# Kernel tuning notes

Measured on AMD Instinct MI355X. Metric: run time of the kernel, lower is better.

Reference implementation:

```python
"""Hybrid diffusion / flow-matching backbone: 4 interleaved post-norm (DeepNorm) layers over latent tokens with an un-noised context prefix.

Inputs:  x (BATCH, SEQ, D_MODEL) noisy latent tokens (flattened grid, row = t // GRID_W, col = t % GRID_W)
         c (BATCH, D_MODEL) per-sample conditioning vector
         ctx (BATCH, CTX_LEN, D_MODEL) context tokens, c_ctx (D_MODEL,) learned context modulation vector
         plus all per-layer parameters.
Output:  latent stream (BATCH, SEQ, D_MODEL).
Layer i uses token mixer (i mod 2): 0 = chunked gMLP spatial-gating unit, 1 = bidirectional multi-scale retention
(chunkwise recurrent form); every layer is followed by a squared-ReLU MLP. Each sub-layer: h = x*(1+scale)+shift,
x <- LayerNorm(alpha*x + gate*f(h)).
"""
import jax
import jax.numpy as jnp
from jax import lax

D_MODEL = 1024
BATCH = 32
SEQ = 2048
DEPTH = 4

GRID_W = 64
CTX_LEN = 256
N_MIXERS = 2
CHUNK_A = 128
D_A = 2 * D_MODEL
GROUPS_A = 8
RET_HEADS = 4
RET_DK = D_MODEL // RET_HEADS
RET_DV = 2 * RET_DK
RET_CHUNK = 128
QK_W = RET_HEADS * RET_DK
V_W = RET_HEADS * RET_DV
B_IN_W = 2 * QK_W + 3 * V_W
ROPE_BASE = 10000.0
D_FF = 4 * D_MODEL
LN_EPS = 1e-5
DN_ALPHA = (2 * DEPTH) ** 0.25
DN_BETA = (8 * DEPTH) ** -0.25
N_A_LAYERS = (DEPTH + 1) // 2
N_B_LAYERS = DEPTH // 2


def _layernorm(x, g, b):
    x32 = x.astype(jnp.float32)
    mu = jnp.mean(x32, -1, keepdims=True)
    var = jnp.mean(jnp.square(x32 - mu), -1, keepdims=True)
    return ((x32 - mu) * lax.rsqrt(var + LN_EPS)).astype(x.dtype) * g + b


def _headnorm(y):
    mu = jnp.mean(y, -1, keepdims=True)
    var = jnp.mean(jnp.square(y - mu), -1, keepdims=True)
    return (y - mu) * lax.rsqrt(var + LN_EPS)


def _sq_relu_mlp(h, w1, w2):
    return jnp.square(jax.nn.relu(h @ w1)) @ w2


def _chunk_gmlp(h, w_in, b_in, ln_g, ln_b, w_s, b_s, w_out):
    bn, L, _ = h.shape
    z = jax.nn.gelu(h @ w_in + b_in, approximate=False)
    u, v = z[..., :D_A], z[..., D_A:]
    v = _layernorm(v, ln_g, ln_b)
    v = v.reshape(bn, L // CHUNK_A, CHUNK_A, GROUPS_A, D_A // GROUPS_A)
    s = jnp.einsum('gij,bnjgc->bnigc', w_s, v) + b_s.T[:, :, None]
    return (u * s.reshape(bn, L, D_A)) @ w_out


def _rope_2d_tables(L, dtype):
    t = jnp.arange(L)
    row = (t // GRID_W).astype(jnp.float32)
    col = (t % GRID_W).astype(jnp.float32)
    n_freq = RET_DK // 4
    inv = ROPE_BASE ** (-jnp.arange(n_freq, dtype=jnp.float32) / n_freq)
    ang = jnp.concatenate([row[:, None] * inv, col[:, None] * inv], -1)
    return jnp.cos(ang).astype(dtype), jnp.sin(ang).astype(dtype)


def _rope(t, cos, sin):
    half = t.shape[-1] // 2
    t1, t2 = t[..., :half], t[..., half:]
    cs, sn = cos[None, :, None, :], sin[None, :, None, :]
    return jnp.concatenate([t1 * cs - t2 * sn, t1 * sn + t2 * cs], -1)


def _retention_scan(q, k, v, log_gamma, s0):
    '''Chunkwise-recurrent retention in one direction.
    q, k: (B, L, H, Dk); v: (B, L, H, Dv); log_gamma: (H,) float32; s0: (B, H, Dk, Dv) float32.
    Returns outputs (B, L, H, Dv) float32 and final state (B, H, Dk, Dv).'''
    bn, L, H, _ = q.shape
    dv = v.shape[-1]
    C = RET_CHUNK
    n = L // C
    pos = jnp.arange(C, dtype=jnp.float32)
    diff = pos[:, None] - pos[None, :]
    decay_in = jnp.where(diff[None] >= 0, jnp.exp(log_gamma[:, None, None] * jnp.maximum(diff, 0.0)[None]), 0.0)
    xi = jnp.exp(log_gamma[None, :] * (pos[:, None] + 1.0))
    zeta = jnp.exp(log_gamma[None, :] * (C - 1.0 - pos[:, None]))
    gamma_c = jnp.exp(log_gamma * C)

    def to_chunks(t):
        return t.astype(jnp.float32).reshape(bn, n, C, H, t.shape[-1]).swapaxes(0, 1)

    def step(S, qkv):
        qc, kc, vc = qkv
        scores = jnp.einsum('bihd,bjhd->bhij', qc, kc) * decay_in[None]
        intra = jnp.einsum('bhij,bjhe->bihe', scores, vc)
        inter = jnp.einsum('bihd,bhde->bihe', qc, S) * xi[None, :, :, None]
        S = S * gamma_c[None, :, None, None] + jnp.einsum('bjhd,bjhe->bhde', kc * zeta[None, :, :, None], vc)
        return S, intra + inter

    S, out = lax.scan(step, s0, (to_chunks(q), to_chunks(k), to_chunks(v)))
    return out.swapaxes(0, 1).reshape(bn, L, H, dv), S


def _retention_out(o_f, o_b, g_f, g_b, w_out):
    y = _headnorm(o_f) * jax.nn.silu(g_f.astype(jnp.float32)) + _headnorm(o_b) * jax.nn.silu(g_b.astype(jnp.float32))
    bn, L = y.shape[:2]
    return y.reshape(bn, L, V_W).astype(w_out.dtype) @ w_out


def _split_heads(p, bn, L):
    q = p[..., :QK_W].reshape(bn, L, RET_HEADS, RET_DK)
    k = p[..., QK_W:2 * QK_W].reshape(bn, L, RET_HEADS, RET_DK) * (RET_DK ** -0.5)
    v = p[..., 2 * QK_W:2 * QK_W + V_W].reshape(bn, L, RET_HEADS, RET_DV)
    return q, k, v


def _gates(p, bn, L):
    o = 2 * QK_W + V_W
    g_f = p[..., o:o + V_W].reshape(bn, L, RET_HEADS, RET_DV)
    g_b = p[..., o + V_W:o + 2 * V_W].reshape(bn, L, RET_HEADS, RET_DV)
    return g_f, g_b


def _retention_mixer(h_l, h_c, w_in, decay_p, w_out, need_ctx_out):
    bn, L, _ = h_l.shape
    lc = h_c.shape[1]
    log_gamma = jnp.log1p(-jnp.exp(decay_p.astype(jnp.float32)))
    flip = lambda t: jnp.flip(t, 1)

    p_c = h_c @ (w_in if need_ctx_out else w_in[:, :2 * QK_W + V_W])
    q_c, k_c, v_c = _split_heads(p_c, bn, lc)
    s0 = jnp.zeros((bn, RET_HEADS, RET_DK, RET_DV), jnp.float32)
    of_c, s_f = _retention_scan(q_c, k_c, v_c, log_gamma[0], s0)
    ob_c, s_b = _retention_scan(flip(q_c), flip(k_c), flip(v_c), log_gamma[1], s0)

    p_l = h_l @ w_in
    q_l, k_l, v_l = _split_heads(p_l, bn, L)
    cos, sin = _rope_2d_tables(L, q_l.dtype)
    q_l, k_l = _rope(q_l, cos, sin), _rope(k_l, cos, sin)
    of_l, _ = _retention_scan(q_l, k_l, v_l, log_gamma[0], s_f)
    ob_l, _ = _retention_scan(flip(q_l), flip(k_l), flip(v_l), log_gamma[1], s_b)
    gf_l, gb_l = _gates(p_l, bn, L)
    y_l = _retention_out(of_l, flip(ob_l), gf_l, gb_l, w_out)
    if need_ctx_out:
        gf_c, gb_c = _gates(p_c, bn, lc)
        y_c = _retention_out(of_c, flip(ob_c), gf_c, gb_c, w_out)
    else:
        y_c = None
    return y_l, y_c


def setup_inputs(seed: int = 0) -> dict:
    key = jax.random.key(seed)
    ks = jax.random.split(key, 26)
    f32 = jnp.float32

    def nrm(k, shape, scale=1.0):
        return jax.random.normal(k, shape, f32) * scale

    h_idx = jnp.arange(RET_HEADS, dtype=f32)
    decay_base = -(5.0 + h_idx) * jnp.log(2.0)
    return {
        'x': nrm(ks[0], (BATCH, SEQ, D_MODEL)),
        'c': nrm(ks[1], (BATCH, D_MODEL)),
        'ctx': nrm(ks[2], (BATCH, CTX_LEN, D_MODEL)),
        'c_ctx': nrm(ks[3], (D_MODEL,)),
        'ada_w': nrm(ks[4], (DEPTH, D_MODEL, 6 * D_MODEL), D_MODEL ** -0.5),
        'ada_b': nrm(ks[5], (DEPTH, 6 * D_MODEL), 0.02),
        'ln1_g': 1.0 + nrm(ks[6], (DEPTH, D_MODEL), 0.02),
        'ln1_b': nrm(ks[7], (DEPTH, D_MODEL), 0.02),
        'ln2_g': 1.0 + nrm(ks[8], (DEPTH, D_MODEL), 0.02),
        'ln2_b': nrm(ks[9], (DEPTH, D_MODEL), 0.02),
        'ffn_w1': nrm(ks[10], (DEPTH, D_MODEL, D_FF), D_MODEL ** -0.5),
        'ffn_w2': nrm(ks[11], (DEPTH, D_FF, D_MODEL), D_FF ** -0.5 * DN_BETA),
        'a_w_in': nrm(ks[12], (N_A_LAYERS, D_MODEL, 2 * D_A), D_MODEL ** -0.5),
        'a_b_in': nrm(ks[13], (N_A_LAYERS, 2 * D_A), 0.02),
        'a_ln_g': 1.0 + nrm(ks[14], (N_A_LAYERS, D_A), 0.02),
        'a_ln_b': nrm(ks[15], (N_A_LAYERS, D_A), 0.02),
        'a_w_s': nrm(ks[16], (N_A_LAYERS, GROUPS_A, CHUNK_A, CHUNK_A), CHUNK_A ** -0.5),
        'a_b_s': 1.0 + nrm(ks[17], (N_A_LAYERS, GROUPS_A, CHUNK_A), 0.02),
        'a_w_out': nrm(ks[18], (N_A_LAYERS, D_A, D_MODEL), D_A ** -0.5 * DN_BETA),
        'b_w_in': nrm(ks[19], (N_B_LAYERS, D_MODEL, B_IN_W), D_MODEL ** -0.5),
        'b_decay': jnp.broadcast_to(decay_base, (N_B_LAYERS, 2, RET_HEADS)) + nrm(ks[20], (N_B_LAYERS, 2, RET_HEADS), 0.05),
        'b_w_out': nrm(ks[21], (N_B_LAYERS, V_W, D_MODEL), V_W ** -0.5 * DN_BETA),
    }


def reference(x, c, ctx, c_ctx, ada_w, ada_b, ln1_g, ln1_b, ln2_g, ln2_b, ffn_w1, ffn_w2,
              a_w_in, a_b_in, a_ln_g, a_ln_b, a_w_s, a_b_s, a_w_out, b_w_in, b_decay, b_w_out):
    sc = jax.nn.silu(c)
    scc = jax.nn.silu(c_ctx)
    for i in range(DEPTH):
        need_ctx_out = i < DEPTH - 1
        mod_l = sc @ ada_w[i] + ada_b[i]
        sh1, s1, g1, sh2, s2, g2 = jnp.split(mod_l[:, None, :], 6, axis=-1)
        mod_c = scc @ ada_w[i] + ada_b[i]
        sh1c, s1c, g1c, sh2c, s2c, g2c = jnp.split(mod_c, 6, axis=-1)
        j = i // N_MIXERS
        h_l = x * (1.0 + s1) + sh1
        if i % N_MIXERS == 0:
            y_l = _chunk_gmlp(h_l, a_w_in[j], a_b_in[j], a_ln_g[j], a_ln_b[j], a_w_s[j], a_b_s[j], a_w_out[j])
            if need_ctx_out:
                y_c = _chunk_gmlp(ctx * (1.0 + s1c) + sh1c, a_w_in[j], a_b_in[j], a_ln_g[j], a_ln_b[j],
                                  a_w_s[j], a_b_s[j], a_w_out[j])
        else:
            y_l, y_c = _retention_mixer(h_l, ctx * (1.0 + s1c) + sh1c, b_w_in[j], b_decay[j], b_w_out[j],
                                        need_ctx_out)
        x = _layernorm(DN_ALPHA * x + g1 * y_l, ln1_g[i], ln1_b[i])
        x = _layernorm(DN_ALPHA * x + g2 * _sq_relu_mlp(x * (1.0 + s2) + sh2, ffn_w1[i], ffn_w2[i]),
                       ln2_g[i], ln2_b[i])
        if need_ctx_out:
            ctx = _layernorm(DN_ALPHA * ctx + g1c * y_c, ln1_g[i], ln1_b[i])
            ctx = _layernorm(DN_ALPHA * ctx + g2c * _sq_relu_mlp(ctx * (1.0 + s2c) + sh2c, ffn_w1[i], ffn_w2[i]),
                             ln2_g[i], ln2_b[i])
    return x
```

## Files before the change

### kernel.hip

```cpp
#include <hip/hip_runtime.h>
#include <hip/hip_cooperative_groups.h>
#include <cstdio>
#include <cstdint>
#include <cstddef>
namespace pg8 {
#define PG8_LAS __attribute__((address_space(3)))
typedef unsigned short bf16_t;
typedef short bf16x8 __attribute__((ext_vector_type(8)));
typedef float f32x4 __attribute__((ext_vector_type(4)));
typedef unsigned u32x4 __attribute__((ext_vector_type(4)));
constexpr int BM = 256, BK = 64, HALF = 128, HTB = HALF * BK * 2  , STAGE_BYTES = 8 * HTB, NXCD = 8, WGM = 8;

__host__ __device__ __forceinline__ int lds_byte(int r, int c) { const int st = (r >> 4) * 2 + (c >> 5), rr = r & 15, cc = c & 31, ob = rr * 64 + cc * 2; return st * 1024 + (ob ^ (((ob >> 9) & 1) << 5)); }
__host__ __device__ __forceinline__ void stage_rc(int b, int& R, int& C) { const int st = b / 1024, sb = b % 1024, swz = sb ^ (((sb >> 9) & 1) << 5); R = (st >> 1) * 16 + swz / 64; C = (st & 1) * 32 + (swz % 64) / 2; }
__host__ __device__ __forceinline__ int perm32(int rho) { const int n = rho >> 4, i = rho & 15; return 8 * (i >> 2) + 4 * n + (i & 3); }

struct Unit { int pm, pn; };
struct Gemm { const bf16_t* A; const bf16_t* Bt; int K, lda, ldb; };


__device__ __forceinline__ unsigned cvt_pk_bf16(float lo, float hi) { unsigned r; asm volatile("v_cvt_pk_bf16_f32 %0, %1, %2" : "=v"(r) : "v"(lo), "v"(hi)); return r; }
typedef float f32x2 __attribute__((ext_vector_type(2)));
__device__ __forceinline__ f32x2 gelu_pk(f32x2 v) {
    const f32x2 av = __builtin_elementwise_abs(v), d = av * 0.2316418882f + 1.0f;
// ... 134 lines not shown
typedef unsigned u32x2 __attribute__((ext_vector_type(2)));

constexpr int DM = 1024, NB = 32, RPB = 2304, MT = NB * RPB;
constexpr int HROWS = MT / 2;
constexpr int NTHR = 512, LDS_BYTES = 147456;
constexpr float LN_EPS = 1e-5f;
constexpr float DN_ALPHA = 1.6817928305074290f;

constexpr size_t SZ_W4 = (size_t)4096 * 1024 * 2;
constexpr size_t WS_MOD = 4096;
constexpr size_t WS_ROPE = WS_MOD + (size_t)4 * 33 * 6144 * 4;
constexpr size_t WS_CX = WS_ROPE + (size_t)2 * 2048 * 128 * 4;
constexpr size_t WS_WA_IN = WS_CX + (size_t)32 * 256 * 1024 * 4;
constexpr size_t WS_WA_OUT = WS_WA_IN + 2 * SZ_W4;
constexpr size_t WS_WB_QKV = WS_WA_OUT + SZ_W4;
constexpr size_t WS_WB_GATE = WS_WB_QKV + 2 * SZ_W4;
constexpr size_t WS_WB_OUT = WS_WB_GATE + 2 * SZ_W4;
constexpr size_t WS_W1 = WS_WB_OUT + SZ_W4;
constexpr size_t WS_W2 = WS_W1 + 4 * SZ_W4;
constexpr size_t WS_WS = WS_W2 + 4 * SZ_W4;
constexpr size_t WS_H = WS_WS + (size_t)2 * 8 * 128 * 128 * 2;
constexpr size_t WS_Z = WS_H + (size_t)MT * 1024 * 2;
constexpr size_t WS_ST = WS_Z + (size_t)MT * 4096 * 2;
constexpr size_t WS_BAR = WS_ST + (size_t)HROWS * 128 * 4;
constexpr size_t WS_END = WS_BAR + 16384;
constexpr int MODN = 4 * 33 * 6144;

struct Params {
    const float *x, *c, *ctx, *c_ctx, *ada_w, *ada_b, *ln1_g, *ln1_b, *ln2_g, *ln2_b, *ffn_w1, *ffn_w2, *a_w_in, *a_b_in, *a_ln_g, *a_ln_b, *a_w_s, *a_b_s, *a_w_out, *b_w_in, *b_decay, *b_w_out;
    float* out; unsigned char* ws;
};
typedef const unsigned long long __attribute__((address_space(4)))* KP64;
__device__ __forceinline__ Params kparams() {
    Params r;
#if defined(__HIP_DEVICE_COMPILE__)
    KP64 kp = (KP64)__builtin_amdgcn_kernarg_segment_ptr(); asm volatile("" : "+s"(kp));
    unsigned long long* d = (unsigned long long*)&r;
#pragma unroll
    for (int i = 0; i < (int)(sizeof(Params) / 8); ++i) d[i] = kp[i];
#endif
    return r;
}

__device__ __forceinline__ float bflo(unsigned w) { return __uint_as_float(w << 16); }
__device__ __forceinline__ float bfhi(unsigned w) { return __uint_as_float(w & 0xffff0000u); }
__device__ __forceinline__ float silu_f(float x) { return x / (1.f + __expf(-x)); }
__device__ __forceinline__ float wave_sum(float v) {
#pragma unroll
// ... 141 lines not shown
                    const int t = (pb - 1) * 256 + ai * 128 + wr * 64 + m * 16 + fr;
                    const f32x4 c0 = *(const f32x4*)(rc + t * 128 + i0), c1 = *(const f32x4*)(rc + t * 128 + i0 + 4);
                    const f32x4 s0 = *(const f32x4*)(rs + t * 128 + i0), s1 = *(const f32x4*)(rs + t * 128 + i0 + 4);
                    const f32x4 o0 = a0 * c0 - b0 * s0, o1 = a1 * c1 - b1 * s1, p0 = a0 * s0 + b0 * c0, p1 = a1 * s1 + b1 * c1;
                    a0 = o0; a1 = o1; b0 = p0; b1 = p1;
                }
                u32x4 w; w.x = cvt_pk_bf16(a0[0], a0[1]); w.y = cvt_pk_bf16(a0[2], a0[3]); w.z = cvt_pk_bf16(a1[0], a1[1]); w.w = cvt_pk_bf16(a1[2], a1[3]);
                *(u32x4*)rowp = w;
                w.x = cvt_pk_bf16(b0[0], b0[1]); w.y = cvt_pk_bf16(b0[2], b0[3]); w.z = cvt_pk_bf16(b1[0], b1[1]); w.w = cvt_pk_bf16(b1[2], b1[3]);
                *(u32x4*)(rowp + 128) = w;
            }
    }
};
struct EpiGate {
    static constexpr bool PERM = true, AFTER_DRAIN = false;
    bf16_t* O; const float* ST;
    __device__ __forceinline__ void operator()(const f32x4 (&acc)[2][2][4][2], const Unit& u, int wr, int wc, int fr, int fq) const {
        const int row0 = u.pm * 256 + wr * 64 + fr, ch0 = u.pn * 128 + wc * 32 + 8 * fq, h = ch0 >> 9;
#pragma unroll
        for (int ai = 0; ai < 2; ++ai)
#pragma unroll
            for (int m = 0; m < 4; ++m) {
                const ptrdiff_t row = row0 + ai * 128 + m * 16;
                const float* sp = ST + (row * 4 + h) * 32;
                float mean[2], rstd[2];
#pragma unroll
                for (int d = 0; d < 2; ++d) {
                    const f32x4 p0 = *(const f32x4*)(sp + d * 16), p1 = *(const f32x4*)(sp + d * 16 + 4), p2 = *(const f32x4*)(sp + d * 16 + 8), p3 = *(const f32x4*)(sp + d * 16 + 12);
                    const float s = (p0[0] + p0[2]) + (p1[0] + p1[2]) + (p2[0] + p2[2]) + (p3[0] + p3[2]);
                    const float q = (p0[1] + p0[3]) + (p1[1] + p1[3]) + (p2[1] + p2[3]) + (p3[1] + p3[3]);
                    const float mu = s * (1.f / 512.f); const float var = fmaxf(q * (1.f / 512.f) - mu * mu, 0.f);
                    mean[d] = mu; rstd[d] = 1.0f / sqrtf(var + LN_EPS);
                }
                bf16_t* op = O + row * 4096 + ch0;
                const u32x4 of = *(const u32x4*)op, ob = *(const u32x4*)(op + 2048);
                float y[8];
#pragma unroll
                for (int e = 0; e < 8; ++e) {
                    const unsigned wf = of[e >> 1], wb = ob[e >> 1];
                    const float vf = (e & 1) ? bfhi(wf) : bflo(wf), vb = (e & 1) ? bfhi(wb) : bflo(wb);
                    const float gf = acc[ai][0][m][e >> 2][e & 3], gb = acc[ai][1][m][e >> 2][e & 3];
                    y[e] = (vf - mean[0]) * rstd[0] * silu_f(gf) + (vb - mean[1]) * rstd[1] * silu_f(gb);
                }
                u32x4 w; w.x = cvt_pk_bf16(y[0], y[1]); w.y = cvt_pk_bf16(y[2], y[3]); w.z = cvt_pk_bf16(y[4], y[5]); w.w = cvt_pk_bf16(y[6], y[7]);
                *(u32x4*)op = w;
            }
    }
};

template <class Epi> __device__ __forceinline__ void run_gemm(LAS unsigned char* lds, const bf16_t* A, int lda, const bf16_t* Bt, int K, int nM, int nN, int pm_off, int skip, const Epi& E) {
    pg8::Gemm g{A, Bt, K, lda, K}; Sched S; S.init(nM, nN, (int)gridDim.x, (int)blockIdx.x, pm_off, skip);
    pg8::gemm_phase<Epi, Sched, true, true>(lds, g, S, E);
}

__device__ __forceinline__ void conv_tile(LAS unsigned char* lds, const float* src, int ld, int col0, int k0, int n0, bf16_t* dst, int Kdst, bool gate, int tid) {
    LAS bf16_t* T = (LAS bf16_t*)lds;
#pragma unroll
    for (int it = 0; it < 2; ++it) {
        const int kk = (tid >> 4) + 32 * it, n4 = (tid & 15) * 4;
        const f32x4 v = *(const f32x4*)(src + (size_t)(k0 + kk) * ld + col0 + n0 + n4);
        const unsigned p01 = cvt_pk_bf16(v[0], v[1]), p23 = cvt_pk_bf16(v[2], v[3]);
        T[(n4 + 0) * 72 + kk] = (bf16_t)(p01 & 0xffffu); T[(n4 + 1) * 72 + kk] = (bf16_t)(p01 >> 16);
        T[(n4 + 2) * 72 + kk] = (bf16_t)(p23 & 0xffffu); T[(n4 + 3) * 72 + kk] = (bf16_t)(p23 >> 16);
    }
    __syncthreads();
// ... 81 lines not shown
    int tid = threadIdx.x; asm volatile("" : "+v"(tid));
    const int lane = tid & 63, wid = tid >> 6;
    float* mod = (float*)(p.ws + WS_MOD);
    const float* part = (const float*)(p.ws + WS_ST);
    for (int i = (blockIdx.x * NTHR + tid) * 4; i < MODN; i += gridDim.x * NTHR * 4)
        *(f32x4*)(mod + i) = (*(const f32x4*)(part + i) + *(const f32x4*)(part + MODN + i)) + (*(const f32x4*)(part + 2 * MODN + i) + *(const f32x4*)(part + 3 * MODN + i));
    bf16_t* H = (bf16_t*)(p.ws + WS_H);
    for (int r = blockIdx.x * 8 + wid; r < MT; r += gridDim.x * 8) {
        const int b = r / RPB, j = r - b * RPB; const bool isctx = j < 256;
        const float* xs = isctx ? p.ctx + ((size_t)b * 256 + j) * 1024 : p.x + ((size_t)b * 2048 + (j - 256)) * 1024;
        const float* mr = part + (size_t)(isctx ? 32 : b) * 6144;
#pragma unroll
        for (int q = 0; q < 4; ++q) {
            const int col = q * 256 + lane * 4;
            const f32x4 xv = *(const f32x4*)(xs + col);
            const f32x4 sh = (*(const f32x4*)(mr + col) + *(const f32x4*)(mr + MODN + col)) + (*(const f32x4*)(mr + 2 * MODN + col) + *(const f32x4*)(mr + 3 * MODN + col));
            const f32x4 sc = (*(const f32x4*)(mr + 1024 + col) + *(const f32x4*)(mr + MODN + 1024 + col)) + (*(const f32x4*)(mr + 2 * MODN + 1024 + col) + *(const f32x4*)(mr + 3 * MODN + 1024 + col));
            const f32x4 h = xv * (sc + 1.0f) + sh;
            *(u32x2*)(H + (size_t)r * 1024 + col) = pack4(h);
        }
    }
}

__device__ __forceinline__ void ln_phase(int l, int which, bool last) {
    const Params p = kparams();
    const float* xl_src = (l == 0 && which == 0) ? p.x : p.out; const float* xc_src = (l == 0 && which == 0) ? p.ctx : (const float*)(p.ws + WS_CX);
    const int gate_off = which ? 5120 : 2048; const float* lng = (which ? p.ln2_g : p.ln1_g) + l * 1024; const float* lnb = (which ? p.ln2_b : p.ln1_b) + l * 1024;
    const int l_next = which ? (last ? l : l + 1) : l, sh_off = which ? 0 : 3072, sc_off = which ? 1024 : 4096; const bool write_h = which ? !last : true, skipctx = last;
    int tid = threadIdx.x; asm volatile("" : "+v"(tid));
    const int lane = tid & 63, wid = tid >> 6;
    const float* mod = (const float*)(p.ws + WS_MOD);
    bf16_t* H = (bf16_t*)(p.ws + WS_H);
    float* CX = (float*)(p.ws + WS_CX);
    const int nw = gridDim.x * 8;
    for (int rb = blockIdx.x * 8 + wid; rb < MT; rb += 2 * nw) {
        const float* xs[2]; float* xd[2]; int mrow[2]; bool act[2]; size_t hoff[2];
        f32x4 t[2][4]; float s[2];
#pragma unroll
        for (int k = 0; k < 2; ++k) {
            const int r = rb + k * nw; const int rr = r < MT ? r : rb;
            const int b = rr / RPB, j = rr - b * RPB; const bool isctx = j < 256;
            act[k] = (r < MT) && !(isctx && skipctx);
            const size_t xo = isctx ? ((size_t)b * 256 + j) * 1024 : ((size_t)b * 2048 + (j - 256)) * 1024;
            xs[k] = (isctx ? xc_src : xl_src) + xo; xd[k] = (isctx ? CX : p.out) + xo; mrow[k] = isctx ? 32 : b; hoff[k] = (size_t)rr * 1024;
            const float* gate = mod + ((size_t)l * 33 + mrow[k]) * 6144 + gate_off;
            s[k] = 0.f;
#pragma unroll
// ... 1 lines not shown
                const int col = q * 256 + lane * 4;
                const f32x4 xv = *(const f32x4*)(xs[k] + col), gv = *(const f32x4*)(gate + col);
                const u32x2 yw = *(const u32x2*)(H + hoff[k] + col);
                const f32x4 yv = {bflo(yw.x), bfhi(yw.x), bflo(yw.y), bfhi(yw.y)};
                t[k][q] = xv * DN_ALPHA + gv * yv;
                s[k] += (t[k][q][0] + t[k][q][1]) + (t[k][q][2] + t[k][q][3]);
            }
        }
#pragma unroll
        for (int k = 0; k < 2; ++k) {
            const float mean = wave_sum(s[k]) * (1.f / 1024.f);
            float v = 0.f;
#pragma unroll
            for (int q = 0; q < 4; ++q) { const f32x4 d = t[k][q] - mean; v += (d[0] * d[0] + d[1] * d[1]) + (d[2] * d[2] + d[3] * d[3]); }
            const float rstd = 1.0f / sqrtf(wave_sum(v) * (1.f / 1024.f) + LN_EPS);
            const float* shp = mod + ((size_t)l_next * 33 + mrow[k]) * 6144 + sh_off;
            const float* scp = mod + ((size_t)l_next * 33 + mrow[k]) * 6144 + sc_off;
            if (act[k]) {
#pragma unroll
                for (int q = 0; q < 4; ++q) {
                    const int col = q * 256 + lane * 4;
                    const f32x4 g4 = *(const f32x4*)(lng + col), b4 = *(const f32x4*)(lnb + col);
                    const f32x4 xn = (t[k][q] - mean) * rstd * g4 + b4;
                    *(f32x4*)(xd[k] + col) = xn;
                    if (write_h) {
                        const f32x4 sh = *(const f32x4*)(shp + col), sc = *(const f32x4*)(scp + col);
                        *(u32x2*)(H + hoff[k] + col) = pack4(xn * (sc + 1.0f) + sh);
                    }
                }
            }
        }
    }
}

__device__ __forceinline__ void gating_phase(LAS unsigned char* lds, int jl) {
    const Params p = kparams();
    int tid_ = threadIdx.x; asm volatile("" : "+v"(tid_));
    const int tid = tid_, lane = tid & 63, wid = tid >> 6, fr = lane & 15, fq = lane >> 4;
    bf16_t* Z = (bf16_t*)(p.ws + WS_Z);
    const bf16_t* Wsb = (const bf16_t*)(p.ws + WS_WS) + (size_t)jl * 8 * 128 * 128;
    const float* lng = p.a_ln_g + jl * 2048; const float* lnb = p.a_ln_b + jl * 2048; const float* bs = p.a_b_s + jl * 8 * 128;
    LAS unsigned char* VN = lds;
    LAS unsigned char* WSI = lds + 67584;
    LAS float* STAT = (LAS float*)(lds + 102400);
    const int wc2 = wid & 3, wi2 = wid >> 2;
    for (int ci = blockIdx.x; ci < MT / 128; ci += gridDim.x) {
        const size_t row0 = (size_t)ci * 128;
        for (int tt = 0; tt < 16; ++tt) {
            const int j = wid * 16 + tt;
            const bf16_t* vp = Z + (row0 + j) * 4096 + 2048 + lane * 8;
            u32x4 raw[4]; float s = 0.f;
#pragma unroll
            for (int q = 0; q < 4; ++q) { raw[q] = *(const u32x4*)(vp + q * 512);
#pragma unroll
                for (int e = 0; e < 4; ++e) s += bflo(raw[q][e]) + bfhi(raw[q][e]); }
            const float mean = wave_sum(s) * (1.f / 2048.f);
            float v = 0.f;
#pragma unroll
// ... 30 lines not shown
#pragma unroll
                for (int b = 0; b < 4; ++b) acc[a][b] = (f32x4){0.f, 0.f, 0.f, 0.f};
#pragma unroll
            for (int ks = 0; ks < 4; ++ks) {
                bf16x8 af[4], bf[4];
#pragma unroll
                for (int ct = 0; ct < 4; ++ct) af[ct] = frag_tr(VN, 528, ks * 32, (4 * wc2 + ct) * 16, lane);
#pragma unroll
                for (int it = 0; it < 4; ++it) bf[it] = frag_row(WSI, 272, (4 * wi2 + it) * 16, ks * 32, lane);
#pragma unroll
                for (int ct = 0; ct < 4; ++ct)
#pragma unroll
                    for (int it = 0; it < 4; ++it) acc[ct][it] = mfma16(af[ct], bf[it], acc[ct][it]);
            }
#pragma unroll
            for (int it = 0; it < 4; ++it) {
                const int i = (4 * wi2 + it) * 16 + fr; const float bsv = bs[g * 128 + i];
#pragma unroll
                for (int ct = 0; ct < 4; ++ct) {
                    bf16_t* up = Z + (row0 + i) * 4096 + g * 256 + (4 * wc2 + ct) * 16 + 4 * fq;
                    const u32x2 uu = *(const u32x2*)up;
                    const f32x4 sv = acc[ct][it] + bsv;
                    const f32x4 o = {bflo(uu.x) * sv[0], bfhi(uu.x) * sv[1], bflo(uu.y) * sv[2], bfhi(uu.y) * sv[3]};
                    *(u32x2*)up = pack4(o);
                }
            }
            __syncthreads();
        }
    }
}

__device__ __forceinline__ void retention_phase(LAS unsigned char* lds, int jl) {
    const Params p = kparams();
    const bf16_t* QKV = (const bf16_t*)(p.ws + WS_Z);
    bf16_t* O = (bf16_t*)(p.ws + WS_Z) + (size_t)HROWS * 4096;
    float* ST = (float*)(p.ws + WS_ST);
    LAS unsigned char* QH = lds;
    LAS unsigned char* KH = lds + 34816;
    LAS unsigned char* SH = lds + 69632;
    LAS unsigned char* VZ = lds + 104448;
    for (int idx = blockIdx.x; idx < 512; idx += gridDim.x) {
        const int es = idx & 3, dir = (idx >> 2) & 1, h = (idx >> 3) & 3, bl = idx >> 5;
        const float lg = log1pf(-__expf(p.b_decay[(jl * 2 + dir) * 4 + h]));
        const float gc = __expf(lg * 128.f);
        f32x4 accS[2][2][4];
#pragma unroll
        for (int a = 0; a < 2; ++a)
#pragma unroll
            for (int b = 0; b < 2; ++b)
#pragma unroll
                for (int c = 0; c < 4; ++c) accS[a][b][c] = (f32x4){0.f, 0.f, 0.f, 0.f};
        for (int step = 0; step < 18; ++step) {
            int tid_ = threadIdx.x; asm volatile("" : "+v"(tid_));
            const int tid = tid_, lane = tid & 63, wid = __builtin_amdgcn_readfirstlane(tid >> 6), fr = lane & 15, fq = lane >> 4;
            const int wlo = wid & 3, whi = wid >> 2;
            const int n = dir == 0 ? step : (step < 2 ? 1 - step : 19 - step);
            const size_t row0 = (size_t)bl * RPB + n * 128;
            f32x4 accP[4][2], accO[4][2];
#pragma unroll
            for (int a = 0; a < 4; ++a)
#pragma unroll
                for (int b = 0; b < 2; ++b) { accP[a][b] = (f32x4){0.f, 0.f, 0.f, 0.f}; accO[a][b] = (f32x4){0.f, 0.f, 0.f, 0.f}; }
#pragma unroll
            for (int x = 0; x < 4; ++x) {
                const int q = tid + 512 * x, j = q >> 4, ec = (q & 15) * 8;
                const u32x4 raw = *(const u32x4*)(QKV + (row0 + j) * 4096 + 2048 + h * 512 + es * 128 + ec);
                const float z = __expf(lg * (float)(dir ? j : 127 - j));
                u32x4 w;
                w.x = cvt_pk_bf16(bflo(raw.x) * z, bfhi(raw.x) * z); w.y = cvt_pk_bf16(bflo(raw.y) * z, bfhi(raw.y) * z);
                w.z = cvt_pk_bf16(bflo(raw.z) * z, bfhi(raw.z) * z); w.w = cvt_pk_bf16(bflo(raw.w) * z, bfhi(raw.w) * z);
                *(LAS u32x4*)(VZ + j * 272 + ec * 2) = w;
            }
#pragma unroll
            for (int dh = 0; dh < 2; ++dh) {
                {
                    const int i = tid >> 4, dc = (tid & 15) * 8;
                    const bf16_t* rp = QKV + (row0 + i) * 4096 + h * 256 + dh * 128 + dc;
                    LAS unsigned char* lq = QH + i * 272 + dc * 2;
                    u32x4 t0 = *(const u32x4*)rp, t1 = *(const u32x4*)(rp + 32 * 4096), t2 = *(const u32x4*)(rp + 64 * 4096), t3 = *(const u32x4*)(rp + 96 * 4096);
                    *(LAS u32x4*)lq = t0; *(LAS u32x4*)(lq + 32 * 272) = t1; *(LAS u32x4*)(lq + 64 * 272) = t2; *(LAS u32x4*)(lq + 96 * 272) = t3;
                    __builtin_amdgcn_sched_barrier(0);
                    t0 = *(const u32x4*)(rp + 1024); t1 = *(const u32x4*)(rp + 1024 + 32 * 4096); t2 = *(const u32x4*)(rp + 1024 + 64 * 4096); t3 = *(const u32x4*)(rp + 1024 + 96 * 4096);
                    *(LAS u32x4*)(lq + 34816) = t0; *(LAS u32x4*)(lq + 34816 + 32 * 272) = t1; *(LAS u32x4*)(lq + 34816 + 64 * 272) = t2; *(LAS u32x4*)(lq + 34816 + 96 * 272) = t3;
                    __builtin_amdgcn_sched_barrier(0);
                }
#pragma unroll
                for (int dt = 0; dt < 2; ++dt)
#pragma unroll
                    for (int et = 0; et < 4; ++et)
                        *(LAS u32x2*)(SH + ((4 * whi + et) * 16 + fr) * 272 + ((2 * wlo + dt) * 16 + 4 * fq) * 2) = pack4(accS[dh][dt][et]);
                __syncthreads();
#pragma unroll
                for (int ks = 0; ks < 4; ++ks) {
                    bf16x8 qf[2], kf[4];
#pragma unroll
                    for (int it = 0; it < 2; ++it) qf[it] = frag_row(QH, 272, (2 * wlo + it) * 16, ks * 32, lane);
#pragma unroll
                    for (int jt = 0; jt < 4; ++jt) kf[jt] = frag_row(KH, 272, (4 * whi + jt) * 16, ks * 32, lane);
#pragma unroll
                    for (int jt = 0; jt < 4; ++jt)
#pragma unroll
                        for (int it = 0; it < 2; ++it) accP[jt][it] = mfma16(kf[jt], qf[it], accP[jt][it]);
                    __builtin_amdgcn_sched_barrier(0);
                }
#pragma unroll
                for (int ks = 0; ks < 4; ++ks) {
                    bf16x8 qf[2], sf[4];
#pragma unroll
                    for (int it = 0; it < 2; ++it) qf[it] = frag_row(QH, 272, (2 * wlo + it) * 16, ks * 32, lane);
#pragma unroll
                    for (int et = 0; et < 4; ++et) sf[et] = frag_row(SH, 272, (4 * whi + et) * 16, ks * 32, lane);
#pragma unroll
                    for (int et = 0; et < 4; ++et)
#pragma unroll
                        for (int it = 0; it < 2; ++it) accO[et][it] = mfma16(sf[et], qf[it], accO[et][it]);
                    __builtin_amdgcn_sched_barrier(0);
                }
#pragma unroll
                for (int dt = 0; dt < 2; ++dt)
#pragma unroll
                    for (int et = 0; et < 4; ++et) accS[dh][dt][et] = accS[dh][dt][et] * gc;
#pragma unroll
                for (int ks = 0; ks < 4; ++ks) {
                    bf16x8 kt[2], vt[4];
#pragma unroll
                    for (int dt = 0; dt < 2; ++dt) kt[dt] = frag_tr(KH, 272, ks * 32, (2 * wlo + dt) * 16, lane);
#pragma unroll
                    for (int et = 0; et < 4; ++et) vt[et] = frag_tr(VZ, 272, ks * 32, (4 * whi + et) * 16, lane);
#pragma unroll
                    for (int dt = 0; dt < 2; ++dt)
#pragma unroll
                        for (int et = 0; et < 4; ++et) accS[dh][dt][et] = mfma16(kt[dt], vt[et], accS[dh][dt][et]);
                    __builtin_amdgcn_sched_barrier(0);
                }
                __syncthreads();
            }
#pragma unroll
            for (int it = 0; it < 2; ++it) {
                const int i = (2 * wlo + it) * 16 + fr;
                const float xi = __expf(lg * (float)(dir ? 128 - i : i + 1));
                const float mk = __expf(lg * (float)(dir ? -i : i - 127));
#pragma unroll
                for (int et = 0; et < 4; ++et) accO[et][it] = accO[et][it] * xi;
#pragma unroll
                for (int jt = 0; jt < 4; ++jt) {
                    const int j0 = (4 * whi + jt) * 16 + 4 * fq;
                    f32x4 pv; const int d0 = dir ? (j0 - i) : (i - j0), ds = dir ? 1 : -1;
#pragma unroll
                    for (int r = 0; r < 4; ++r) { const float mr = fminf(fmaxf((float)(d0 + r * ds + 1), 0.f), 1.f); pv[r] = accP[jt][it][r] * (mk * mr); }
                    *(LAS u32x2*)(QH + i * 272 + j0 * 2) = pack4(pv);
                }
            }
            __syncthreads();
#pragma unroll
            for (int ks = 0; ks < 4; ++ks) {
                bf16x8 pf[2], vt[4];
#pragma unroll
                for (int it = 0; it < 2; ++it) pf[it] = frag_row(QH, 272, (2 * wlo + it) * 16, ks * 32, lane);
#pragma unroll
                for (int et = 0; et < 4; ++et) vt[et] = frag_tr(VZ, 272, ks * 32, (4 * whi + et) * 16, lane);
#pragma unroll
                for (int et = 0; et < 4; ++et)
#pragma unroll
                    for (int it = 0; it < 2; ++it) accO[et][it] = mfma16(vt[et], pf[it], accO[et][it]);
                __builtin_amdgcn_sched_barrier(0);
            }
#pragma unroll
            for (int it = 0; it < 2; ++it) {
                const size_t row = row0 + (2 * wlo + it) * 16 + fr;
                float s = 0.f, q2 = 0.f;
#pragma unroll
                for (int et = 0; et < 4; ++et) {
                    const f32x4 v = accO[et][it];
                    s += (v[0] + v[1]) + (v[2] + v[3]); q2 += (v[0] * v[0] + v[1] * v[1]) + (v[2] * v[2] + v[3] * v[3]);
                    *(u32x2*)(O + row * 4096 + dir * 2048 + h * 512 + es * 128 + (4 * whi + et) * 16 + 4 * fq) = pack4(v);
                }
                s += __shfl_xor(s, 16); s += __shfl_xor(s, 32); q2 += __shfl_xor(q2, 16); q2 += __shfl_xor(q2, 32);
                if (fq == 0) *(f32x2*)(ST + ((row * 4 + h) * 2 + dir) * 16 + (es * 2 + whi) * 2) = (f32x2){s, q2};
            }
            __syncthreads();
        }
    }
}

__device__ __forceinline__ void gemm_a_in(LAS unsigned char* lds, int jl) {
    const Params p = kparams(); unsigned char* ws = p.ws;
    EpiAct<1> E{(bf16_t*)(ws + WS_Z), 4096, p.a_b_in + jl * 4096};
    run_gemm(lds, (const bf16_t*)(ws + WS_H), 1024, (const bf16_t*)(ws + WS_WA_IN + jl * SZ_W4), 1024, MT / 256, 16, 0, 0, E);
}
__device__ __forceinline__ void gemm_out(LAS unsigned char* lds, size_t w_off, int K, int hb, int mode) {
    const Params p = kparams(); unsigned char* ws = p.ws;
    EpiAct<0> E{(bf16_t*)(ws + WS_H), 1024, nullptr};
    const bf16_t* Z = (const bf16_t*)(ws + WS_Z);
    const bf16_t* A = (mode == 1 || mode == 2) ? Z + (ptrdiff_t)HROWS * 4096 - (ptrdiff_t)hb * HROWS * 4096 : Z;
    const int nM = mode == 0 ? 288 : mode == 1 ? 144 : mode == 2 ? 128 : 256;
    run_gemm(lds, A, 4096, (const bf16_t*)(ws + w_off), K, nM, 4, (mode == 1 || mode == 2) ? hb * 144 : 0, mode >= 2 ? 1 : 0, E);
}
__device__ __forceinline__ void gemm_qkv(LAS unsigned char* lds, int jl, int hb) {
    const Params p = kparams(); unsigned char* ws = p.ws;
    const float* rc = (const float*)(ws + WS_ROPE);
    EpiQKV E{(bf16_t*)(ws + WS_Z) - (ptrdiff_t)hb * HROWS * 4096, rc, rc + 2048 * 128};
    run_gemm(lds, (const bf16_t*)(ws + WS_H), 1024, (const bf16_t*)(ws + WS_WB_QKV + jl * SZ_W4), 1024, 144, 16, hb * 144, 0, E);
}
__device__ __forceinline__ void gemm_gate(LAS unsigned char* lds, int jl, int hb, bool last) {
    const Params p = kparams(); unsigned char* ws = p.ws;
    EpiGate E{(bf16_t*)(ws + WS_Z) + (ptrdiff_t)HROWS * 4096 - (ptrdiff_t)hb * HROWS * 4096, (const float*)(ws + WS_ST) - (ptrdiff_t)hb * HROWS * 128};
    run_gemm(lds, (const bf16_t*)(ws + WS_H), 1024, (const bf16_t*)(ws + WS_WB_GATE + jl * SZ_W4), 1024, last ? 128 : 144, 16, hb * 144, last ? 1 : 0, E);
}
__device__ __forceinline__ void gemm_w1(LAS unsigned char* lds, int l, bool last) {
    const Params p = kparams(); unsigned char* ws = p.ws;
    EpiAct<2> E{(bf16_t*)(ws + WS_Z), 4096, nullptr};
    run_gemm(lds, (const bf16_t*)(ws + WS_H), 1024, (const bf16_t*)(ws + WS_W1 + l * SZ_W4), 1024, last ? 256 : 288, 16, 0, last ? 1 : 0, E);
}

#ifndef REP_SYNC
#define REP_SYNC 1
#endif
#ifndef REP_RET
#define REP_RET 1
#endif
#ifndef REP_GEMM
#define REP_GEMM 1
#endif
#ifndef REP_PRO
#define REP_PRO 1
#endif
#define GSYNC() do { for (int s_ = 0; s_ < REP_SYNC; ++s_) xcd_barrier(xbar); } while (0)
#define REPG(stmt) do { for (int r_ = 0; r_ < REP_GEMM; ++r_) { stmt; } } while (0)
__global__ void __launch_bounds__(NTHR, 2) fwd_kernel(Params pdummy) {
    extern __shared__ __attribute__((aligned(16))) unsigned char smem[];
    LAS unsigned char* lds = (LAS unsigned char*)smem;
    cg::grid_group grid = cg::this_grid();
    volatile LAS unsigned* bst = (volatile LAS unsigned*)(lds + LDS_BYTES - 16);
    unsigned* barw;
    { const Params p0 = kparams(); barw = (unsigned*)(p0.ws + WS_BAR);
      if (threadIdx.x < 4) bst[threadIdx.x] = 0u;
      if (blockIdx.x == 0) for (int i = threadIdx.x; i < XCD_BAR_WORDS; i += NTHR) barw[i] = 0u; }
    for (int r_ = 0; r_ < REP_PRO; ++r_) prologue0(lds);
    grid.sync();
    const XcdBarrier xbar = xcd_barrier_post(barw, bst);
    for (int r_ = 0; r_ < REP_PRO; ++r_) prologue1();
    GSYNC();
#pragma unroll 1
    for (int l = 0; l < 4; ++l) {
        const int jl = l >> 1; const bool last = (l == 3);
        if ((l & 1) == 0) {
            REPG(gemm_a_in(lds, jl));
            GSYNC();
            gating_phase(lds, jl);
            GSYNC();
            REPG(gemm_out(lds, WS_WA_OUT + jl * (SZ_W4 / 2), 2048, 0, 0));
            GSYNC();
        } else {
#pragma unroll 1
            for (int hb = 0; hb < 2; ++hb) {
                REPG(gemm_qkv(lds, jl, hb));
                GSYNC();
                for (int r_ = 0; r_ < REP_RET; ++r_) retention_phase(lds, jl);
                GSYNC();
                gemm_gate(lds, jl, hb, last);
                GSYNC();
                REPG(gemm_out(lds, WS_WB_OUT + jl * (SZ_W4 / 2), 2048, hb, last ? 2 : 1));
                GSYNC();
            }
        }
        ln_phase(l, 0, last);
        GSYNC();
        REPG(gemm_w1(lds, l, last));
        GSYNC();
        REPG(gemm_out(lds, WS_W2 + l * SZ_W4, 4096, 0, last ? 3 : 0));
        GSYNC();
        ln_phase(l, 1, last);
        if (!last) GSYNC();
    }
}

extern "C" void kernel_launch(void* const* d_in, const int* in_sizes, int n_in, void* d_out, int out_size, void* d_ws, size_t ws_size, hipStream_t stream) {
    static int grid = 0;
    if (grid == 0) {
        if (n_in != 22 || ws_size < WS_END) { fprintf(stderr, "kernel_launch: need 22 inputs and %zu bytes of workspace (got %d, %zu)\n", (size_t)WS_END, n_in, ws_size); grid = -1; return; }
        int dev = 0, cus = 0, per_cu = 0;
        (void)hipGetDevice(&dev); (void)hipDeviceGetAttribute(&cus, hipDeviceAttributeMultiprocessorCount, dev);
        if (hipFuncSetAttribute((const void*)fwd_kernel, hipFuncAttributeMaxDynamicSharedMemorySize, LDS_BYTES) != hipSuccess) fprintf(stderr, "kernel_launch: hipFuncSetAttribute failed\n");
        if (hipOccupancyMaxActiveBlocksPerMultiprocessor(&per_cu, (const void*)fwd_kernel, NTHR, LDS_BYTES) != hipSuccess || per_cu < 1) fprintf(stderr, "kernel_launch: occupancy query says %d blocks per CU\n", per_cu);
        (void)hipGetLastError();
        grid = cus > 0 ? cus : 256;
    }
    if (grid < 0) return;
    Params p{};
    const float** pp = (const float**)&p;
    for (int i = 0; i < 22; ++i) pp[i] = (const float*)d_in[i];
    p.out = (float*)d_out; p.ws = (unsigned char*)d_ws;
    void* args[] = {&p};
    const hipError_t e = hipLaunchCooperativeKernel((const void*)fwd_kernel, dim3(grid), dim3(NTHR), args, LDS_BYTES, stream);
// ... 3 lines not shown
```

Baseline: 14.40 ms.

## Prefetch retention chunks into registers, skip masked MFMAs, precompute gate norm stats

The retention phase now loads the next chunk's Q/K/V into registers during current compute, swaps __syncthreads for lighter barriers, and skips MFMA tiles that the causal/anti-causal mask zeroes. The last of four arrival counters per (batch, head, direction) folds the partial sums into final mean/rstd values, so the gate GEMM epilogue reads one float4 per row instead of reducing 32 partials. SiLU is computed with a fast reciprocal. Probe-only paths for the gating and LN phases are added behind macros. The trade-offs are higher register pressure, an atomic counter plus fence per block, and a wider barrier-word clear.

Measured after the change: 13.84 ms. -3.9%, faster.

```diff
diff --git a/kernel.hip b/kernel.hip
--- a/kernel.hip
+++ b/kernel.hip
@@ -180,8 +180,10 @@
 constexpr size_t WS_H = WS_WS + (size_t)2 * 8 * 128 * 128 * 2;
 constexpr size_t WS_Z = WS_H + (size_t)MT * 1024 * 2;
 constexpr size_t WS_ST = WS_Z + (size_t)MT * 4096 * 2;
-constexpr size_t WS_BAR = WS_ST + (size_t)HROWS * 128 * 4;
+constexpr size_t WS_FT = WS_ST + (size_t)HROWS * 128 * 4;
+constexpr size_t WS_BAR = WS_FT + (size_t)HROWS * 16 * 4;
 constexpr size_t WS_END = WS_BAR + 16384;
+constexpr int CNT_WORD0 = 3584;
 constexpr int MODN = 4 * 33 * 6144;
 
 struct Params {
@@ -369,16 +371,8 @@
 #pragma unroll
             for (int m = 0; m < 4; ++m) {
                 const ptrdiff_t row = row0 + ai * 128 + m * 16;
-                const float* sp = ST + (row * 4 + h) * 32;
-                float mean[2], rstd[2];
-#pragma unroll
-                for (int d = 0; d < 2; ++d) {
-                    const f32x4 p0 = *(const f32x4*)(sp + d * 16), p1 = *(const f32x4*)(sp + d * 16 + 4), p2 = *(const f32x4*)(sp + d * 16 + 8), p3 = *(const f32x4*)(sp + d * 16 + 12);
-                    const float s = (p0[0] + p0[2]) + (p1[0] + p1[2]) + (p2[0] + p2[2]) + (p3[0] + p3[2]);
-                    const float q = (p0[1] + p0[3]) + (p1[1] + p1[3]) + (p2[1] + p2[3]) + (p3[1] + p3[3]);
-                    const float mu = s * (1.f / 512.f); const float var = fmaxf(q * (1.f / 512.f) - mu * mu, 0.f);
-                    mean[d] = mu; rstd[d] = 1.0f / sqrtf(var + LN_EPS);
-                }
+                const f32x4 st4 = *(const f32x4*)(ST + (row * 4 + h) * 4);
+                const float mean[2] = {st4[0], st4[2]}, rstd[2] = {st4[1], st4[3]};
                 bf16_t* op = O + row * 4096 + ch0;
                 const u32x4 of = *(const u32x4*)op, ob = *(const u32x4*)(op + 2048);
                 float y[8];
@@ -387,7 +381,7 @@
                     const unsigned wf = of[e >> 1], wb = ob[e >> 1];
                     const float vf = (e & 1) ? bfhi(wf) : bflo(wf), vb = (e & 1) ? bfhi(wb) : bflo(wb);
                     const float gf = acc[ai][0][m][e >> 2][e & 3], gb = acc[ai][1][m][e >> 2][e & 3];
-                    y[e] = (vf - mean[0]) * rstd[0] * silu_f(gf) + (vb - mean[1]) * rstd[1] * silu_f(gb);
+                    y[e] = (vf - mean[0]) * rstd[0] * (gf * __builtin_amdgcn_rcpf(1.f + __expf(-gf))) + (vb - mean[1]) * rstd[1] * (gb * __builtin_amdgcn_rcpf(1.f + __expf(-gb)));
                 }
                 u32x4 w; w.x = cvt_pk_bf16(y[0], y[1]); w.y = cvt_pk_bf16(y[2], y[3]); w.z = cvt_pk_bf16(y[4], y[5]); w.w = cvt_pk_bf16(y[6], y[7]);
                 *(u32x4*)op = w;
@@ -515,7 +509,7 @@
     }
 }
 
-__device__ __forceinline__ void ln_phase(int l, int which, bool last) {
+__device__ __forceinline__ void ln_phase(int l, int which, bool last, bool redirect = false) {
     const Params p = kparams();
     const float* xl_src = (l == 0 && which == 0) ? p.x : p.out; const float* xc_src = (l == 0 && which == 0) ? p.ctx : (const float*)(p.ws + WS_CX);
     const int gate_off = which ? 5120 : 2048; const float* lng = (which ? p.ln2_g : p.ln1_g) + l * 1024; const float* lnb = (which ? p.ln2_b : p.ln1_b) + l * 1024;
@@ -563,18 +557,21 @@
                     const int col = q * 256 + lane * 4;
                     const f32x4 g4 = *(const f32x4*)(lng + col), b4 = *(const f32x4*)(lnb + col);
                     const f32x4 xn = (t[k][q] - mean) * rstd * g4 + b4;
+                    if (redirect) { *(f32x4*)((float*)(p.ws + WS_Z) + hoff[k] + col) = xn; *(u32x2*)((bf16_t*)(p.ws + WS_Z) + (size_t)MT * 2048 + hoff[k] + col) = pack4(xn); }
+                    else {
                     *(f32x4*)(xd[k] + col) = xn;
                     if (write_h) {
                         const f32x4 sh = *(const f32x4*)(shp + col), sc = *(const f32x4*)(scp + col);
                         *(u32x2*)(H + hoff[k] + col) = pack4(xn * (sc + 1.0f) + sh);
                     }
-                }
-            }
-        }
-    }
-}
-
-__device__ __forceinline__ void gating_phase(LAS unsigned char* lds, int jl) {
+                    }
+                }
+            }
+        }
+    }
+}
+
+__device__ __forceinline__ void gating_phase(LAS unsigned char* lds, int jl, bool redirect = false) {
     const Params p = kparams();
     int tid_ = threadIdx.x; asm volatile("" : "+v"(tid_));
     const int tid = tid_, lane = tid & 63, wid = tid >> 6, fr = lane & 15, fq = lane >> 4;
@@ -651,7 +648,7 @@
                     const u32x2 uu = *(const u32x2*)up;
                     const f32x4 sv = acc[ct][it] + bsv;
                     const f32x4 o = {bflo(uu.x) * sv[0], bfhi(uu.x) * sv[1], bflo(uu.y) * sv[2], bfhi(uu.y) * sv[3]};
-                    *(u32x2*)up = pack4(o);
+                    if (redirect) *(u32x2*)((bf16_t*)(p.ws + WS_H) + ((row0 + i) & 0x7fff) * 2048 + g * 256 + (4 * wc2 + ct) * 16 + 4 * fq) = pack4(o); else *(u32x2*)up = pack4(o);
                 }
             }
             __syncthreads();
@@ -679,66 +676,75 @@
             for (int b = 0; b < 2; ++b)
 #pragma unroll
                 for (int c = 0; c < 4; ++c) accS[a][b][c] = (f32x4){0.f, 0.f, 0.f, 0.f};
+        u32x4 rq[4], rk[4], rv[4];
+#define RET_CHUNK(st_) ((dir == 0) ? (st_) : ((st_) < 2 ? 1 - (st_) : 19 - (st_)))
+#define RET_LOADQK(r0_, dh_) do { const bf16_t* rp_ = QKV + ((r0_) + (tidp >> 4)) * 4096 + h * 256 + (dh_) * 128 + (tidp & 15) * 8; \
+        _Pragma("unroll") for (int x_ = 0; x_ < 4; ++x_) { rq[x_] = *(const u32x4*)(rp_ + x_ * 32 * 4096); rk[x_] = *(const u32x4*)(rp_ + 1024 + x_ * 32 * 4096); } } while (0)
+#define RET_LOADV(r0_) do { const bf16_t* rp_ = QKV + ((r0_) + (tidp >> 4)) * 4096 + 2048 + h * 512 + es * 128 + (tidp & 15) * 8; \
+        _Pragma("unroll") for (int x_ = 0; x_ < 4; ++x_) rv[x_] = *(const u32x4*)(rp_ + x_ * 32 * 4096); } while (0)
+#define RET_BAR() do { asm volatile("s_waitcnt lgkmcnt(0)" ::: "memory"); __builtin_amdgcn_s_barrier(); asm volatile("" ::: "memory"); } while (0)
+        {
+            int tidp = threadIdx.x; asm volatile("" : "+v"(tidp));
+            const size_t r0 = (size_t)bl * RPB + RET_CHUNK(0) * 128;
+            RET_LOADV(r0); RET_LOADQK(r0, 0);
+        }
         for (int step = 0; step < 18; ++step) {
             int tid_ = threadIdx.x; asm volatile("" : "+v"(tid_));
-            const int tid = tid_, lane = tid & 63, wid = __builtin_amdgcn_readfirstlane(tid >> 6), fr = lane & 15, fq = lane >> 4;
+            const int tid = tid_, tidp = tid_, lane = tid & 63, wid = __builtin_amdgcn_readfirstlane(tid >> 6), fr = lane & 15, fq = lane >> 4;
             const int wlo = wid & 3, whi = wid >> 2;
-            const int n = dir == 0 ? step : (step < 2 ? 1 - step : 19 - step);
+            const int n = RET_CHUNK(step);
             const size_t row0 = (size_t)bl * RPB + n * 128;
+            const size_t row0n = (size_t)bl * RPB + RET_CHUNK(step + 1 < 18 ? step + 1 : step) * 128;
             f32x4 accP[4][2], accO[4][2];
 #pragma unroll
             for (int a = 0; a < 4; ++a)
 #pragma unroll
                 for (int b = 0; b < 2; ++b) { accP[a][b] = (f32x4){0.f, 0.f, 0.f, 0.f}; accO[a][b] = (f32x4){0.f, 0.f, 0.f, 0.f}; }
-#pragma unroll
-            for (int x = 0; x < 4; ++x) {
-                const int q = tid + 512 * x, j = q >> 4, ec = (q & 15) * 8;
-                const u32x4 raw = *(const u32x4*)(QKV + (row0 + j) * 4096 + 2048 + h * 512 + es * 128 + ec);
-                const float z = __expf(lg * (float)(dir ? j : 127 - j));
-                u32x4 w;
-                w.x = cvt_pk_bf16(bflo(raw.x) * z, bfhi(raw.x) * z); w.y = cvt_pk_bf16(bflo(raw.y) * z, bfhi(raw.y) * z);
-                w.z = cvt_pk_bf16(bflo(raw.z) * z, bfhi(raw.z) * z); w.w = cvt_pk_bf16(bflo(raw.w) * z, bfhi(raw.w) * z);
-                *(LAS u32x4*)(VZ + j * 272 + ec * 2) = w;
+            bool pv_ok[4][2];
+#pragma unroll
+            for (int jt = 0; jt < 4; ++jt)
+#pragma unroll
+                for (int it = 0; it < 2; ++it) pv_ok[jt][it] = dir ? (4 * whi + jt >= 2 * wlo + it) : (4 * whi + jt <= 2 * wlo + it);
+            {
+                const int j = tid >> 4, ec = (tid & 15) * 8;
+#pragma unroll
+                for (int x = 0; x < 4; ++x) {
+                    const int jj = j + 32 * x;
+                    const float z = __expf(lg * (float)(dir ? jj : 127 - jj));
+                    u32x4 w; const u32x4 raw = rv[x];
+                    w.x = cvt_pk_bf16(bflo(raw.x) * z, bfhi(raw.x) * z); w.y = cvt_pk_bf16(bflo(raw.y) * z, bfhi(raw.y) * z);
+                    w.z = cvt_pk_bf16(bflo(raw.z) * z, bfhi(raw.z) * z); w.w = cvt_pk_bf16(bflo(raw.w) * z, bfhi(raw.w) * z);
+                    *(LAS u32x4*)(VZ + jj * 272 + ec * 2) = w;
+                }
             }
 #pragma unroll
             for (int dh = 0; dh < 2; ++dh) {
                 {
-                    const int i = tid >> 4, dc = (tid & 15) * 8;
-                    const bf16_t* rp = QKV + (row0 + i) * 4096 + h * 256 + dh * 128 + dc;
-                    LAS unsigned char* lq = QH + i * 272 + dc * 2;
-                    u32x4 t0 = *(const u32x4*)rp, t1 = *(const u32x4*)(rp + 32 * 4096), t2 = *(const u32x4*)(rp + 64 * 4096), t3 = *(const u32x4*)(rp + 96 * 4096);
-                    *(LAS u32x4*)lq = t0; *(LAS u32x4*)(lq + 32 * 272) = t1; *(LAS u32x4*)(lq + 64 * 272) = t2; *(LAS u32x4*)(lq + 96 * 272) = t3;
-                    __builtin_amdgcn_sched_barrier(0);
-                    t0 = *(const u32x4*)(rp + 1024); t1 = *(const u32x4*)(rp + 1024 + 32 * 4096); t2 = *(const u32x4*)(rp + 1024 + 64 * 4096); t3 = *(const u32x4*)(rp + 1024 + 96 * 4096);
-                    *(LAS u32x4*)(lq + 34816) = t0; *(LAS u32x4*)(lq + 34816 + 32 * 272) = t1; *(LAS u32x4*)(lq + 34816 + 64 * 272) = t2; *(LAS u32x4*)(lq + 34816 + 96 * 272) = t3;
-                    __builtin_amdgcn_sched_barrier(0);
+                    LAS unsigned char* lq = QH + (tid >> 4) * 272 + (tid & 15) * 16;
+#pragma unroll
+                    for (int x = 0; x < 4; ++x) { *(LAS u32x4*)(lq + x * 32 * 272) = rq[x]; *(LAS u32x4*)(lq + 34816 + x * 32 * 272) = rk[x]; }
                 }
 #pragma unroll
                 for (int dt = 0; dt < 2; ++dt)
 #pragma unroll
                     for (int et = 0; et < 4; ++et)
                         *(LAS u32x2*)(SH + ((4 * whi + et) * 16 + fr) * 272 + ((2 * wlo + dt) * 16 + 4 * fq) * 2) = pack4(accS[dh][dt][et]);
-                __syncthreads();
+                __builtin_amdgcn_sched_barrier(0);
+                if (dh == 0) { RET_LOADQK(row0, 1); } else if (step + 1 < 18) { RET_LOADV(row0n); RET_LOADQK(row0n, 0); }
+                RET_BAR();
 #pragma unroll
                 for (int ks = 0; ks < 4; ++ks) {
-                    bf16x8 qf[2], kf[4];
+                    bf16x8 qf[2], kf[4], sf[4];
 #pragma unroll
                     for (int it = 0; it < 2; ++it) qf[it] = frag_row(QH, 272, (2 * wlo + it) * 16, ks * 32, lane);
 #pragma unroll
                     for (int jt = 0; jt < 4; ++jt) kf[jt] = frag_row(KH, 272, (4 * whi + jt) * 16, ks * 32, lane);
 #pragma unroll
+                    for (int et = 0; et < 4; ++et) sf[et] = frag_row(SH, 272, (4 * whi + et) * 16, ks * 32, lane);
+#pragma unroll
                     for (int jt = 0; jt < 4; ++jt)
 #pragma unroll
-                        for (int it = 0; it < 2; ++it) accP[jt][it] = mfma16(kf[jt], qf[it], accP[jt][it]);
-                    __builtin_amdgcn_sched_barrier(0);
-                }
-#pragma unroll
-                for (int ks = 0; ks < 4; ++ks) {
-                    bf16x8 qf[2], sf[4];
-#pragma unroll
-                    for (int it = 0; it < 2; ++it) qf[it] = frag_row(QH, 272, (2 * wlo + it) * 16, ks * 32, lane);
-#pragma unroll
-                    for (int et = 0; et < 4; ++et) sf[et] = frag_row(SH, 272, (4 * whi + et) * 16, ks * 32, lane);
+                        for (int it = 0; it < 2; ++it) if (pv_ok[jt][it]) accP[jt][it] = mfma16(kf[jt], qf[it], accP[jt][it]);
 #pragma unroll
                     for (int et = 0; et < 4; ++et)
 #pragma unroll
@@ -762,7 +768,7 @@
                         for (int et = 0; et < 4; ++et) accS[dh][dt][et] = mfma16(kt[dt], vt[et], accS[dh][dt][et]);
                     __builtin_amdgcn_sched_barrier(0);
                 }
-                __syncthreads();
+                RET_BAR();
             }
 #pragma unroll
             for (int it = 0; it < 2; ++it) {
@@ -780,32 +786,66 @@
                     *(LAS u32x2*)(QH + i * 272 + j0 * 2) = pack4(pv);
                 }
             }
-            __syncthreads();
+            RET_BAR();
 #pragma unroll
             for (int ks = 0; ks < 4; ++ks) {
-                bf16x8 pf[2], vt[4];
-#pragma unroll
-                for (int it = 0; it < 2; ++it) pf[it] = frag_row(QH, 272, (2 * wlo + it) * 16, ks * 32, lane);
-#pragma unroll
-                for (int et = 0; et < 4; ++et) vt[et] = frag_tr(VZ, 272, ks * 32, (4 * whi + et) * 16, lane);
-#pragma unroll
-                for (int et = 0; et < 4; ++et)
-#pragma unroll
-                    for (int it = 0; it < 2; ++it) accO[et][it] = mfma16(vt[et], pf[it], accO[et][it]);
+                bool need[2]; bool any = false;
+#pragma unroll
+                for (int it = 0; it < 2; ++it) { need[it] = dir ? (2 * ks + 1 >= 2 * wlo + it) : (2 * ks <= 2 * wlo + it); any = any || need[it]; }
+                if (any) {
+                    bf16x8 pf[2], vt[4];
+#pragma unroll
+                    for (int it = 0; it < 2; ++it) pf[it] = frag_row(QH, 272, (2 * wlo + it) * 16, ks * 32, lane);
+#pragma unroll
+                    for (int et = 0; et < 4; ++et) vt[et] = frag_tr(VZ, 272, ks * 32, (4 * whi + et) * 16, lane);
+#pragma unroll
+                    for (int et = 0; et < 4; ++et)
+#pragma unroll
+                        for (int it = 0; it < 2; ++it) if (need[it]) accO[et][it] = mfma16(vt[et], pf[it], accO[et][it]);
+                }
                 __builtin_amdgcn_sched_barrier(0);
             }
 #pragma unroll
             for (int it = 0; it < 2; ++it) {
                 const size_t row = row0 + (2 * wlo + it) * 16 + fr;
-                float s = 0.f, q2 = 0.f;
+                float sm = 0.f, q2 = 0.f;
 #pragma unroll
                 for (int et = 0; et < 4; ++et) {
                     const f32x4 v = accO[et][it];
-                    s += (v[0] + v[1]) + (v[2] + v[3]); q2 += (v[0] * v[0] + v[1] * v[1]) + (v[2] * v[2] + v[3] * v[3]);
+                    sm += (v[0] + v[1]) + (v[2] + v[3]); q2 += (v[0] * v[0] + v[1] * v[1]) + (v[2] * v[2] + v[3] * v[3]);
                     *(u32x2*)(O + row * 4096 + dir * 2048 + h * 512 + es * 128 + (4 * whi + et) * 16 + 4 * fq) = pack4(v);
                 }
-                s += __shfl_xor(s, 16); s += __shfl_xor(s, 32); q2 += __shfl_xor(q2, 16); q2 += __shfl_xor(q2, 32);
-                if (fq == 0) *(f32x2*)(ST + ((row * 4 + h) * 2 + dir) * 16 + (es * 2 + whi) * 2) = (f32x2){s, q2};
+                sm += __shfl_xor(sm, 16); sm += __shfl_xor(sm, 32); q2 += __shfl_xor(q2, 16); q2 += __shfl_xor(q2, 32);
+                if (fq == 0) *(f32x2*)(ST + ((row * 4 + h) * 2 + dir) * 16 + (es * 2 + whi) * 2) = (f32x2){sm, q2};
+            }
+            RET_BAR();
+        }
+#undef RET_CHUNK
+#undef RET_LOADQK
+#undef RET_LOADV
+#undef RET_BAR
+        {
+            LAS unsigned* flag = (LAS unsigned*)(lds + 139264);
+            asm volatile("s_waitcnt vmcnt(0)" ::: "memory");
+            __syncthreads();
+            if (threadIdx.x == 0) {
+                __threadfence();
+                const unsigned old = atomicAdd((unsigned*)(p.ws + WS_BAR) + CNT_WORD0 + (bl * 4 + h) * 2 + dir, 1u);
+                flag[0] = ((old & 3u) == 3u) ? 1u : 0u;
+            }
+            __syncthreads();
+            if (flag[0]) {
+                __builtin_amdgcn_fence(__ATOMIC_ACQUIRE, "agent");
+                float* FT = (float*)(p.ws + WS_FT);
+                for (int r = threadIdx.x; r < RPB; r += NTHR) {
+                    const size_t row = (size_t)bl * RPB + r;
+                    const float* sp = ST + ((row * 4 + h) * 2 + dir) * 16;
+                    const f32x4 p0 = *(const f32x4*)sp, p1 = *(const f32x4*)(sp + 4), p2 = *(const f32x4*)(sp + 8), p3 = *(const f32x4*)(sp + 12);
+                    const float sm = (p0[0] + p0[2]) + (p1[0] + p1[2]) + (p2[0] + p2[2]) + (p3[0] + p3[2]);
+                    const float sq = (p0[1] + p0[3]) + (p1[1] + p1[3]) + (p2[1] + p2[3]) + (p3[1] + p3[3]);
+                    const float mu = sm * (1.f / 512.f), var = fmaxf(sq * (1.f / 512.f) - mu * mu, 0.f);
+                    *(f32x2*)(FT + (row * 4 + h) * 4 + dir * 2) = (f32x2){mu, 1.0f / sqrtf(var + LN_EPS)};
+                }
             }
             __syncthreads();
         }
@@ -833,7 +873,7 @@
 }
 __device__ __forceinline__ void gemm_gate(LAS unsigned char* lds, int jl, int hb, bool last) {
     const Params p = kparams(); unsigned char* ws = p.ws;
-    EpiGate E{(bf16_t*)(ws + WS_Z) + (ptrdiff_t)HROWS * 4096 - (ptrdiff_t)hb * HROWS * 4096, (const float*)(ws + WS_ST) - (ptrdiff_t)hb * HROWS * 128};
+    EpiGate E{(bf16_t*)(ws + WS_Z) + (ptrdiff_t)HROWS * 4096 - (ptrdiff_t)hb * HROWS * 4096, (const float*)(ws + WS_FT) - (ptrdiff_t)hb * HROWS * 16};
     run_gemm(lds, (const bf16_t*)(ws + WS_H), 1024, (const bf16_t*)(ws + WS_WB_GATE + jl * SZ_W4), 1024, last ? 128 : 144, 16, hb * 144, last ? 1 : 0, E);
 }
 __device__ __forceinline__ void gemm_w1(LAS unsigned char* lds, int l, bool last) {
@@ -864,7 +904,7 @@
     unsigned* barw;
     { const Params p0 = kparams(); barw = (unsigned*)(p0.ws + WS_BAR);
       if (threadIdx.x < 4) bst[threadIdx.x] = 0u;
-      if (blockIdx.x == 0) for (int i = threadIdx.x; i < XCD_BAR_WORDS; i += NTHR) barw[i] = 0u; }
+      if (blockIdx.x == 0) for (int i = threadIdx.x; i < 4096; i += NTHR) barw[i] = 0u; }
     for (int r_ = 0; r_ < REP_PRO; ++r_) prologue0(lds);
     grid.sync();
     const XcdBarrier xbar = xcd_barrier_post(barw, bst);
@@ -876,7 +916,12 @@
         if ((l & 1) == 0) {
             REPG(gemm_a_in(lds, jl));
             GSYNC();
+#ifdef PROBE_GATE
+#pragma unroll 1
+            for (int rep = 0; rep < 2; ++rep) { gating_phase(lds, jl, rep == 0); if (rep == 0) GSYNC(); }
+#else
             gating_phase(lds, jl);
+#endif
             GSYNC();
             REPG(gemm_out(lds, WS_WA_OUT + jl * (SZ_W4 / 2), 2048, 0, 0));
             GSYNC();
@@ -893,12 +938,18 @@
                 GSYNC();
             }
         }
+#ifdef PROBE_LN
+        ln_phase(l, 0, last, true); GSYNC();
+#endif
         ln_phase(l, 0, last);
         GSYNC();
         REPG(gemm_w1(lds, l, last));
         GSYNC();
         REPG(gemm_out(lds, WS_W2 + l * SZ_W4, 4096, 0, last ? 3 : 0));
         GSYNC();
+#ifdef PROBE_LN
+        ln_phase(l, 1, last, true); GSYNC();
+#endif
         ln_phase(l, 1, last);
         if (!last) GSYNC();
     }
```
